# Performance work log

Hardware: AMD Instinct MI355X
Metric: run time of the kernel (lower is better)

## Reference

```python
import jax, jax.numpy as jnp
from jax import lax

D_MODEL = 1024
BATCH = 16
SEQ = 256
DEPTH = 2
DEC_BATCH = 8
DEC_SEQ = 2048
PAST_LEN = 256

GRID_W = 64
EPS = 1e-6
MLA_HEADS = 4
Q_LORA = 384
KV_LORA = 256
QK_NOPE = 128
QK_ROPE = 64
V_HEAD = 128
MLA_WIDTH = MLA_HEADS * V_HEAD
ROPE_BASE = 10000.0
Q_BLOCK = 128
LRU_WIDTH = 512
LRU_BLOCKS = 4
LRU_BLOCK = LRU_WIDTH // LRU_BLOCKS
CONV_W = 4
CONV_LEFT = 2
LRU_C = 8.0
IN_COLS = Q_LORA + KV_LORA + QK_ROPE + 2 * LRU_WIDTH
IN_SPLITS = (Q_LORA, Q_LORA + KV_LORA, Q_LORA + KV_LORA + QK_ROPE, Q_LORA + KV_LORA + QK_ROPE + LRU_WIDTH)
POOL_WINDOWS = (2, 4, 8, 16)
POOL_GROUP = D_MODEL // len(POOL_WINDOWS)
PEER_HEADS = 8
N_KEYS = 128
N_EXPERTS = N_KEYS * N_KEYS
PEER_DKEY = 256
PEER_TOPK = 16
PEER_CHUNK = 128


def rmsnorm(x, g):
    xf = x.astype(jnp.float32)
    y = xf * lax.rsqrt(jnp.mean(xf * xf, axis=-1, keepdims=True) + EPS)
    return (y * g.astype(jnp.float32)).astype(x.dtype)


def ada_params(cvec, w_mod, b_mod):
    m = jax.nn.silu(cvec) @ w_mod + b_mod
    return jnp.split(m[:, None, :], 6, axis=-1)


def axial_rope(n_tok):
    n_rows = n_tok // GRID_W
    rows = jnp.repeat(jnp.arange(n_rows, dtype=jnp.float32), GRID_W)
    cols = jnp.tile(jnp.arange(GRID_W, dtype=jnp.float32), n_rows)
    axis_dim = QK_ROPE // 2
    inv_freq = ROPE_BASE ** (-jnp.arange(0, axis_dim, 2, dtype=jnp.float32) / axis_dim)
    ang = jnp.concatenate([rows[:, None] * inv_freq, cols[:, None] * inv_freq], axis=-1)
    return jnp.cos(ang), jnp.sin(ang)


def apply_rope(x, cos, sin):
    xf = x.astype(jnp.float32)
    x1, x2 = xf[..., 0::2], xf[..., 1::2]
    rot = jnp.stack([x1 * cos - x2 * sin, x1 * sin + x2 * cos], axis=-1)
    return rot.reshape(x.shape).astype(x.dtype)


def mla_attention(q_nope, q_rope, k_nope, k_rope, v):
    B, Sq, H, _ = q_nope.shape
    nb = Sq // Q_BLOCK
    scale = (QK_NOPE + QK_ROPE) ** -0.5

    def to_blocks(t):
        return jnp.moveaxis(t.reshape(B, nb, Q_BLOCK, *t.shape[2:]), 1, 0)

    def one_block(qs):
        qn, qr = qs
        s = (jnp.einsum('bqhd,bkhd->bhqk', qn, k_nope).astype(jnp.float32)
             + jnp.einsum('bqhd,bkd->bhqk', qr, k_rope).astype(jnp.float32)) * scale
        p = jax.nn.softmax(s, axis=-1).astype(v.dtype)
        return jnp.einsum('bhqk,bkhd->bqhd', p, v)

    out = lax.map(one_block, (to_blocks(q_nope), to_blocks(q_rope)))
    return jnp.moveaxis(out, 0, 1).reshape(B, Sq, H * V_HEAD)


def depthwise_conv(x, w, b):
    S = x.shape[1]
    xp = jnp.pad(x, ((0, 0), (CONV_LEFT, CONV_W - 1 - CONV_LEFT), (0, 0)))
    y = xp[:, 0:S] * w[0]
    for k in range(1, CONV_W):
        y = y + xp[:, k:k + S] * w[k]
    return y + b


def rglru_coeffs(x, w_r, b_r, w_i, b_i, lam):
    B, S, _ = x.shape
    xf = x.astype(jnp.float32)
    xb = xf.reshape(B, S, LRU_BLOCKS, LRU_BLOCK)
    r = jax.nn.sigmoid(jnp.einsum('bsnc,ncd->bsnd', xb, w_r.astype(jnp.float32)).reshape(B, S, LRU_WIDTH) + b_r)
    i = jax.nn.sigmoid(jnp.einsum('bsnc,ncd->bsnd', xb, w_i.astype(jnp.float32)).reshape(B, S, LRU_WIDTH) + b_i)
    log_a = -LRU_C * r * jax.nn.softplus(-lam.astype(jnp.float32))
    a = jnp.exp(log_a)
    bx = jnp.sqrt(-jnp.expm1(2.0 * log_a)) * (i * xf)
    return a, bx


def linear_scan(a, bx, h0, reverse):
    def combine(l, r):
        a_l, b_l = l
        a_r, b_r = r
        return a_l * a_r, a_r * b_l + b_r
    A, Bc = lax.associative_scan(combine, (a, bx), axis=1, reverse=reverse)
    return A * h0[:, None, :] + Bc


def attn_lru_mixer(h, w_in, g_q, w_uq, g_kv, w_ukv, conv_w, conv_b, w_rg, b_rg, w_ig, b_ig, lam, w_o, ctx=None):
    B, S, _ = h.shape
    cq, ckv, krope, ux, ug = jnp.split(h @ w_in, IN_SPLITS, axis=-1)
    q = (rmsnorm(cq, g_q) @ w_uq).reshape(B, S, MLA_HEADS, QK_NOPE + QK_ROPE)
    q_nope, q_rope = q[..., :QK_NOPE], q[..., QK_NOPE:]
    ckv = rmsnorm(ckv, g_kv)
    if ctx is None:
        ckv_keys, krope_keys = ckv, krope
    else:
        ctx_ckv, ctx_krope, ctx_lru = ctx
        cos, sin = axial_rope(S)
        q_rope = apply_rope(q_rope, cos[:, None, :], sin[:, None, :])
        ckv_keys = jnp.concatenate([ctx_ckv.astype(ckv.dtype), ckv], axis=1)
        krope_keys = jnp.concatenate([ctx_krope.astype(krope.dtype), apply_rope(krope, cos, sin)], axis=1)
    Sk = ckv_keys.shape[1]
    kv = (ckv_keys @ w_ukv).reshape(B, Sk, MLA_HEADS, QK_NOPE + V_HEAD)
    attn = mla_attention(q_nope, q_rope, kv[..., :QK_NOPE], krope_keys, kv[..., QK_NOPE:])
    xc = depthwise_conv(ux, conv_w, conv_b)
    a_f, b_f = rglru_coeffs(xc, w_rg[0], b_rg[0], w_ig[0], b_ig[0], lam[0])
    a_b, b_b = rglru_coeffs(xc, w_rg[1], b_rg[1], w_ig[1], b_ig[1], lam[1])
    if ctx is None:
        h0_f = jnp.zeros((B, LRU_WIDTH), jnp.float32)
        h0_b = jnp.zeros((B, LRU_WIDTH), jnp.float32)
    else:
        h0_f = ctx_lru[:, 0].astype(jnp.float32)
        h0_b = ctx_lru[:, 1].astype(jnp.float32)
    h_f = linear_scan(a_f, b_f, h0_f, reverse=False)
    h_b = linear_scan(a_b, b_b, h0_b, reverse=True)
    rec = ((h_f + h_b) * jax.nn.gelu(ug.astype(jnp.float32))).astype(attn.dtype)
    out = jnp.concatenate([attn, rec], axis=-1) @ w_o
    if ctx is None:
        return out, (ckv, krope, jnp.stack([h_f[:, -1], h_b[:, 0]], axis=1))
    return out, None


def pool_mixer(h, w_pool, s_pool):
    B, S, _ = h.shape
    hf = h.astype(jnp.float32)
    cs = jnp.pad(jnp.cumsum(hf, axis=1), ((0, 0), (1, 0), (0, 0)))
    t = jnp.arange(S)
    outs = []
    for g, w in enumerate(POOL_WINDOWS):
        lo = jnp.clip(t - w // 2, 0, S)
        hi = jnp.clip(t + w - w // 2, 0, S)
        csg = cs[..., g * POOL_GROUP:(g + 1) * POOL_GROUP]
        mean = (csg[:, hi] - csg[:, lo]) / (hi - lo).astype(jnp.float32)[None, :, None]
        outs.append(mean - hf[..., g * POOL_GROUP:(g + 1) * POOL_GROUP])
    d = jnp.stack(outs, axis=2)
    y = jnp.einsum('bsgc,gcd->bsgd', d, w_pool.astype(jnp.float32)).reshape(B, S, D_MODEL)
    return (y * s_pool).astype(h.dtype)


def peer_ffn(h, w_q, sub_keys, u, v):
    B, S, D = h.shape
    xs = h.reshape((B * S) // PEER_CHUNK, PEER_CHUNK, D)
    half = PEER_DKEY // 2

    def chunk(xc):
        q = (xc @ w_q).reshape(PEER_CHUNK, PEER_HEADS, 2, half)
        s = jnp.einsum('thpc,hpnc->thpn', q, sub_keys).astype(jnp.float32)
        sv, si = lax.top_k(s, PEER_TOPK)
        cand = sv[..., 0, :, None] + sv[..., 1, None, :]
        cidx = si[..., 0, :, None] * N_KEYS + si[..., 1, None, :]
        fv, fi = lax.top_k(cand.reshape(PEER_CHUNK, PEER_HEADS, PEER_TOPK * PEER_TOPK), PEER_TOPK)
        eidx = jnp.take_along_axis(cidx.reshape(PEER_CHUNK, PEER_HEADS, PEER_TOPK * PEER_TOPK), fi, axis=-1)
        gates = jax.nn.softmax(fv, axis=-1)
        ue = jnp.take(u, eidx, axis=0)
        ve = jnp.take(v, eidx, axis=0)
        act = jax.nn.gelu(jnp.einsum('thkd,td->thk', ue, xc).astype(jnp.float32))
        return jnp.einsum('thk,thkd->td', (gates * act).astype(xc.dtype), ve)

    return lax.map(chunk, xs).reshape(B, S, D)


def setup_inputs(seed: int = 0) -> dict:
    key = jax.random.key(seed)
    ks = iter(jax.random.split(key, 64))

    def nrm(shape, s):
        return jax.random.normal(next(ks), shape, jnp.float32) * s

    def gain(n):
        return 1.0 + nrm((n,), 0.05)

    def lam_init():
        a_c = jax.random.uniform(next(ks), (2, LRU_WIDTH), jnp.float32, 0.9, 0.999)
        a = a_c ** (1.0 / LRU_C)
        return jnp.log(a) - jnp.log1p(-a)

    d_in = D_MODEL ** -0.5
    inp = {}
    inp['x_prompt'] = nrm((BATCH, SEQ, D_MODEL), 1.0)
    inp['x_sample'] = nrm((DEC_BATCH, DEC_SEQ, D_MODEL), 1.0)
    inp['cache_ckv_l0'] = nrm((DEC_BATCH, PAST_LEN, KV_LORA), 1.0)
    inp['cache_krope_l0'] = nrm((DEC_BATCH, PAST_LEN, QK_ROPE), 1.0)
    inp['state_lru_l0'] = nrm((DEC_BATCH, 2, LRU_WIDTH), 0.5)
    inp['c'] = nrm((DEC_BATCH, D_MODEL), 1.0)
    inp['c_ctx'] = nrm((D_MODEL,), 1.0)
    inp['w_mod_l0'] = nrm((D_MODEL, 6 * D_MODEL), 0.5 * d_in)
    inp['b_mod_l0'] = nrm((6 * D_MODEL,), 0.01)
    inp['w_mod_l1'] = nrm((D_MODEL, 6 * D_MODEL), 0.5 * d_in)
    inp['b_mod_l1'] = nrm((6 * D_MODEL,), 0.01)
    inp['g_mix_l0'] = gain(D_MODEL)
    inp['g_ffn_l0'] = gain(D_MODEL)
    inp['g_mix_l1'] = gain(D_MODEL)
    inp['g_ffn_l1'] = gain(D_MODEL)
    inp['w_in_l0'] = nrm((D_MODEL, IN_COLS), d_in)
    inp['g_q_l0'] = gain(Q_LORA)
    inp['w_uq_l0'] = nrm((Q_LORA, MLA_HEADS * (QK_NOPE + QK_ROPE)), Q_LORA ** -0.5)
    inp['g_kv_l0'] = gain(KV_LORA)
    inp['w_ukv_l0'] = nrm((KV_LORA, MLA_HEADS * (QK_NOPE + V_HEAD)), KV_LORA ** -0.5)
    inp['conv_w_l0'] = nrm((CONV_W, LRU_WIDTH), CONV_W ** -0.5)
    inp['conv_b_l0'] = nrm((LRU_WIDTH,), 0.01)
    inp['w_rg_l0'] = nrm((2, LRU_BLOCKS, LRU_BLOCK, LRU_BLOCK), LRU_BLOCK ** -0.5)
    inp['b_rg_l0'] = nrm((2, LRU_WIDTH), 0.01)
    inp['w_ig_l0'] = nrm((2, LRU_BLOCKS, LRU_BLOCK, LRU_BLOCK), LRU_BLOCK ** -0.5)
    inp['b_ig_l0'] = nrm((2, LRU_WIDTH), 0.01)
    inp['lam_l0'] = lam_init()
    inp['w_o_l0'] = nrm((MLA_WIDTH + LRU_WIDTH, D_MODEL), (MLA_WIDTH + LRU_WIDTH) ** -0.5)
    inp['w_pool_l1'] = nrm((len(POOL_WINDOWS), POOL_GROUP, POOL_GROUP), POOL_GROUP ** -0.5)
    inp['s_pool_l1'] = 1.0 + nrm((D_MODEL,), 0.1)
    for l in range(DEPTH):
        inp['peer_wq_l%d' % l] = nrm((D_MODEL, PEER_HEADS * PEER_DKEY), d_in)
        inp['peer_keys_l%d' % l] = nrm((PEER_HEADS, 2, N_KEYS, PEER_DKEY // 2), (PEER_DKEY // 2) ** -0.5)
        inp['peer_u_l%d' % l] = nrm((N_EXPERTS, D_MODEL), d_in)
        inp['peer_v_l%d' % l] = nrm((N_EXPERTS, D_MODEL), PEER_HEADS ** -0.5)
    inp['g_final'] = gain(D_MODEL)
    return inp


def reference(x_prompt, x_sample, cache_ckv_l0, cache_krope_l0, state_lru_l0, c, c_ctx,
              w_mod_l0, b_mod_l0, w_mod_l1, b_mod_l1,
              g_mix_l0, g_ffn_l0, g_mix_l1, g_ffn_l1,
              w_in_l0, g_q_l0, w_uq_l0, g_kv_l0, w_ukv_l0, conv_w_l0, conv_b_l0,
              w_rg_l0, b_rg_l0, w_ig_l0, b_ig_l0, lam_l0, w_o_l0,
              w_pool_l1, s_pool_l1,
              peer_wq_l0, peer_keys_l0, peer_u_l0, peer_v_l0,
# ... rest of the reference not shown
```

## Files before the change

kernel.hip:

```cpp
#include <hip/hip_runtime.h>
#include <hip/hip_cooperative_groups.h>
#include <cstdio>
#include <cstdint>
namespace cg = cooperative_groups;


typedef unsigned short bf16_t;
typedef unsigned char u8_t;
typedef float f32x16 __attribute__((ext_vector_type(16)));
typedef float f32x2 __attribute__((ext_vector_type(2)));
typedef unsigned u32x4 __attribute__((ext_vector_type(4)));
typedef float f32x4v __attribute__((ext_vector_type(4)));

#define T_TOK 20480
#define T_CTX 4096
#define R_KEYS 22528
#define NSTAGE 19
#define NTHR 512
#define NWV 8
#define LAS __attribute__((address_space(3)))

#define XB_TMO      128
#define XB_XCNT(j)  (256  + 64 * (j))
#define XB_XSUB(j)  (1280 + 64 * (j))
// ... 4 lines not shown
#define XB_SPIN_CAP (1u << 22)
__device__ __forceinline__ unsigned xb_ld(unsigned* p)              { return __hip_atomic_load(p, __ATOMIC_RELAXED, __HIP_MEMORY_SCOPE_AGENT); }
__device__ __forceinline__ unsigned xb_add(unsigned* p, unsigned v) { return __hip_atomic_fetch_add(p, v, __ATOMIC_RELAXED, __HIP_MEMORY_SCOPE_AGENT); }
__device__ __forceinline__ unsigned xb_xcc_id() { return (unsigned)__builtin_amdgcn_s_getreg((3 << 11) | 20) & 0xFu; }
#define XB_SPIN(cond, bar) do { unsigned _sp = 0; while (cond) { __builtin_amdgcn_s_sleep(1); \
    if ((++_sp & 255u) == 0u) { if (xb_ld(&(bar)[XB_TMO])) break; if (_sp > XB_SPIN_CAP) { atomicAdd(&(bar)[XB_TMO], 1u); break; } } } } while (0)
struct XcdBarrier { unsigned* bar; unsigned x; volatile LAS unsigned* st; };
__device__ __forceinline__ XcdBarrier xcd_barrier_post(unsigned* bar, volatile LAS unsigned* st) {
    XcdBarrier b; b.bar = bar; b.x = xb_xcc_id(); b.st = st;
    if (threadIdx.x == 0) (void)xb_add(&bar[XB_XCNT(b.x)], 1u);
    return b;
}
__device__ __forceinline__ void xcd_barrier_complete(unsigned* bar, unsigned x, unsigned& nloc, unsigned& nx) {
    const unsigned G = gridDim.x * gridDim.y * gridDim.z;
    unsigned sum, cnt, mine, sp = 0u;
    for (;;) {
        sum = 0u; cnt = 0u; mine = 0u;
#pragma unroll
        for (unsigned j = 0; j < 16; ++j) { const unsigned c = xb_ld(&bar[XB_XCNT(j)]); sum += c; cnt += (c > 0u) ? 1u : 0u; mine = (j == x) ? c : mine; }
        if (sum == G) break;
        __builtin_amdgcn_s_sleep(1);
        if ((++sp & 255u) == 0u) { if (xb_ld(&bar[XB_TMO])) break; if (sp > XB_SPIN_CAP) { atomicAdd(&bar[XB_TMO], 1u); break; } }
    }
    nloc = mine > 0u ? mine : 1u; nx = cnt > 0u ? cnt : 1u;
}
__device__ __forceinline__ int tidx();
__device__ __forceinline__ void xcd_barrier(const XcdBarrier& b) {
    asm volatile("s_waitcnt vmcnt(0)" ::: "memory");
    __syncthreads();
    if (tidx() == 0) {
        unsigned* bar = b.bar;
        __builtin_amdgcn_s_waitcnt(0);
        unsigned nloc = b.st[0], nx = b.st[1];
        if (nloc == 0u) { xcd_barrier_complete(bar, b.x, nloc, nx); b.st[0] = nloc; b.st[1] = nx; }
        const unsigned old = xb_add(&bar[XB_XSUB(b.x)], 1u);
        const unsigned gen = old / nloc;
        if (old + 1u == (gen + 1u) * nloc) {
            __builtin_amdgcn_fence(__ATOMIC_RELEASE, "agent");
            asm volatile("s_waitcnt vmcnt(0)" ::: "memory");
            const unsigned og = xb_add(&bar[XB_TOP], 1u);
            const unsigned tg = og / nx;
            if (og + 1u == (tg + 1u) * nx) xb_add(&bar[XB_TOPGEN], 1u);
            else XB_SPIN(xb_ld(&bar[XB_TOPGEN]) == tg, bar);
            __builtin_amdgcn_fence(__ATOMIC_ACQUIRE, "agent");
            xb_add(&bar[XB_XGEN(b.x)], 1u);
            asm volatile("s_waitcnt vmcnt(0)" ::: "memory");
        } else {
            XB_SPIN(xb_ld(&bar[XB_XGEN(b.x)]) == gen, bar);
            __builtin_amdgcn_fence(__ATOMIC_ACQUIRE, "agent");
            asm volatile("s_waitcnt vmcnt(0)" ::: "memory");
        }
    }
    __syncthreads();
}

struct Params {
    const float *x_prompt, *x_sample, *cache_ckv, *cache_krope, *state_lru, *c, *c_ctx;
    const float *w_mod[2], *b_mod[2], *g_mix[2], *g_ffn[2];
    const float *w_in, *g_q, *w_uq, *g_kv, *w_ukv, *conv_w, *conv_b, *w_rg, *b_rg, *w_ig, *b_ig, *lam, *w_o, *w_pool, *s_pool;
    const float *peer_wq[2], *peer_keys[2], *peer_u[2], *peer_v[2];
    const float* g_final;
    float* out;
    unsigned* bar; float* mod; float* ropetab;
    bf16_t *wt_in, *wt_uq, *wt_ukv, *wt_gate, *wt_o, *wt_pool, *wt_pq[2], *keysb[2];
    u8_t *u8[2], *v8[2]; float *su[2], *sv[2];
    bf16_t *hbuf, *P, *cqn, *ckvk, *kropek, *xc, *ug, *q, *Kn, *vT, *bxb, *qp, *h3;
    float *a, *agg, *gates; int* eidx; bf16_t* xres;
    bf16_t* mix; float *zbuf, *wbuf; unsigned *hqh, *hql; float* hsc; float* spl; bf16_t* a1m;
};

extern __shared__ __attribute__((aligned(16))) unsigned char smem[];
#define WTAB_OFF (131072 + 64)
__device__ __forceinline__ int hw_wave_slot() { return (int)(__builtin_amdgcn_s_getreg(0x2804) & 63u); }
__device__ __forceinline__ void wtab_init() { if ((threadIdx.x & 63) == 0) ((volatile int*)(smem + WTAB_OFF))[hw_wave_slot()] = (int)(threadIdx.x >> 6); }
__device__ __forceinline__ int tidx() {
    const int w = __builtin_amdgcn_readfirstlane(((volatile int*)(smem + WTAB_OFF))[hw_wave_slot()]);
    return (w << 6) | (int)__builtin_amdgcn_mbcnt_hi(~0u, __builtin_amdgcn_mbcnt_lo(~0u, 0u));
}
__device__ __forceinline__ float bf2f(bf16_t v) { return __uint_as_float(((unsigned)v) << 16); }
typedef __bf16 bf16x2_t __attribute__((ext_vector_type(2)));
__device__ __forceinline__ bf16_t f2bf(float f) { return __builtin_bit_cast(unsigned short, (__bf16)f); }
__device__ __forceinline__ unsigned pack_bf16(float a, float b) { bf16x2_t v = {(__bf16)a, (__bf16)b}; return __builtin_bit_cast(unsigned, v); }
typedef unsigned u32x2 __attribute__((ext_vector_type(2)));
#define DPP_F(v, ctrl) __int_as_float(__builtin_amdgcn_update_dpp(0, __float_as_int(v), ctrl, 0xf, 0xf, true))
__device__ __forceinline__ float wave_sum(float v) {
    v += DPP_F(v, 0xB1); v += DPP_F(v, 0x4E); v += DPP_F(v, 0x141); v += DPP_F(v, 0x128);
    u32x2 r = __builtin_amdgcn_permlane16_swap(__float_as_uint(v), __float_as_uint(v), false, false);
    v = __uint_as_float(r[0]) + __uint_as_float(r[1]);
    r = __builtin_amdgcn_permlane32_swap(__float_as_uint(v), __float_as_uint(v), false, false);
    return __uint_as_float(r[0]) + __uint_as_float(r[1]);
}
__device__ __forceinline__ float wave_max(float v) {
    v = fmaxf(v, DPP_F(v, 0xB1)); v = fmaxf(v, DPP_F(v, 0x4E)); v = fmaxf(v, DPP_F(v, 0x141)); v = fmaxf(v, DPP_F(v, 0x128));
    u32x2 r = __builtin_amdgcn_permlane16_swap(__float_as_uint(v), __float_as_uint(v), false, false);
    v = fmaxf(__uint_as_float(r[0]), __uint_as_float(r[1]));
    r = __builtin_amdgcn_permlane32_swap(__float_as_uint(v), __float_as_uint(v), false, false);
    return fmaxf(__uint_as_float(r[0]), __uint_as_float(r[1]));
}
__device__ __forceinline__ float gelu_tanh(float x) {
    const float u = 0.7978845608028654f * (x + 0.044715f * x * x * x);
    const float e = __expf(2.f * u);
    const float th = 1.f - 2.f / (e + 1.f);
    return 0.5f * x * (1.f + th);
}
__device__ __forceinline__ float sigmoidf_(float x) { return 1.f / (1.f + __expf(-x)); }
__device__ __forceinline__ float silu_(float x) { return x / (1.f + __expf(-x)); }

struct TokInfo { int smp, b, s, S, mi, keyrow; };
__device__ __forceinline__ TokInfo tokinfo(int T) {
    TokInfo t;
    if (T < T_CTX) { t.smp = 0; t.b = T >> 8; t.s = T & 255; t.S = 256; t.mi = 0; t.keyrow = T; }
    else { const int u = T - T_CTX; t.smp = 1; t.b = u >> 11; t.s = u & 2047; t.S = 2048; t.mi = 1 + t.b; t.keyrow = T_CTX + t.b * 2304 + 256 + t.s; }
    return t;
}
__device__ __forceinline__ const float* x_in_row(const Params& p, int T) { return T < T_CTX ? p.x_prompt + (size_t)T * 1024 : p.x_sample + (size_t)(T - T_CTX) * 1024; }
__device__ __forceinline__ const float* modv(const Params& p, int l, int mi, int j) { return p.mod + ((size_t)(l * 9 + mi) * 6 + j) * 1024; }

__device__ __forceinline__ void unpack8(const uint4 r, float (&f)[8]) {
    f[0] = __uint_as_float(r.x << 16); f[1] = __uint_as_float(r.x & 0xffff0000u);
    f[2] = __uint_as_float(r.y << 16); f[3] = __uint_as_float(r.y & 0xffff0000u);
    f[4] = __uint_as_float(r.z << 16); f[5] = __uint_as_float(r.z & 0xffff0000u);
    f[6] = __uint_as_float(r.w << 16); f[7] = __uint_as_float(r.w & 0xffff0000u);
}

namespace pg8 {
typedef short bf16x8 __attribute__((ext_vector_type(8)));
typedef float f32x4 __attribute__((ext_vector_type(4)));
constexpr int BM = 256, BK = 64, HALF = 128, HTB = HALF * BK * 2  , STAGE_BYTES = 8 * HTB;
__device__ __forceinline__ int lds_byte(int r, int c) { const int st = (r >> 4) * 2 + (c >> 5), rr = r & 15, cc = c & 31, ob = rr * 64 + cc * 2; return st * 1024 + (ob ^ (((ob >> 9) & 1) << 5)); }
__device__ __forceinline__ void stage_rc(int b, int& R, int& C) { const int st = b / 1024, sb = b % 1024, swz = sb ^ (((sb >> 9) & 1) << 5); R = (st >> 1) * 16 + swz / 64; C = (st & 1) * 32 + (swz % 64) / 2; }
__device__ __forceinline__ int perm32(int rho) { const int n = rho >> 4, i = rho & 15; return 8 * (i >> 2) + 4 * n + (i & 3); }
struct Unit { int pm, pn; const char* A; const char* B; };
template <class Epi, class Sched, bool ALIGN_EPI, bool SP2>
__device__ __forceinline__ void gemm_phase(LAS unsigned char* lds, const int lda, const int ldb, const int K, const Sched& S, const Epi& E) {
    __builtin_amdgcn_sched_barrier(0);
    const int tid = tidx(), wid = __builtin_amdgcn_readfirstlane(tid >> 6), lane = tid & 63, wr = wid >> 2, wc = wid & 3, fr = lane & 15, fq = lane >> 4;
    const int nt = K / BK;
    unsigned voffA[2], voffB[2];
#pragma unroll
    for (int i = 0; i < 2; ++i) { int R, C; stage_rc(tid * 16 + i * 8192, R, C); const int Rb = Epi::PERM ? ((R & ~31) + perm32(R & 31)) : R;
        voffA[i] = (unsigned)(R * lda + C) * 2u; voffB[i] = (unsigned)(Rb * ldb + C) * 2u; }
    const size_t kstep = (size_t)(BK * 2);
    const size_t hstepA = (size_t)HALF * lda * 2, hstepB = (size_t)HALF * ldb * 2;
    const unsigned ldsw = (unsigned)wid * 1024u;
    const int aoff = lds_byte(wr * 64 + fr, fq * 8), boff = lds_byte(wc * 32 + fr, fq * 8);
#define PG8_SA(b, h) (((b) * 2 + (h)) * HTB)
#define PG8_SB(b, h) ((4 + (b) * 2 + (h)) * HTB)
#define PG8_STAGE(bufoff, gbase, voff) do { _Pragma("unroll") for (int _i = 0; _i < 2; ++_i) \
        __builtin_amdgcn_global_load_lds((const unsigned*)((const char*)(gbase) + (voff)[_i]), (LAS unsigned*)(lds + (bufoff) + ldsw + _i * 8192), 16, 0, 0); } while (0)
#define PG8_LDA(dst, b, h) do { _Pragma("unroll") for (int m = 0; m < 4; ++m) _Pragma("unroll") for (int k = 0; k < 2; ++k) dst[m][k] = *(const LAS bf16x8*)(lds + PG8_SA(b, h) + aoff + m * 2048 + k * 1024); } while (0)
#define PG8_LDB(dst, b, h) do { _Pragma("unroll") for (int n = 0; n < 2; ++n) _Pragma("unroll") for (int k = 0; k < 2; ++k) dst[n][k] = *(const LAS bf16x8*)(lds + PG8_SB(b, h) + boff + n * 2048 + k * 1024); } while (0)
#define PG8_MMA(ai, bj, At, Bt) do { __builtin_amdgcn_s_setprio(1); _Pragma("unroll") for (int m = 0; m < 4; ++m) _Pragma("unroll") for (int n = 0; n < 2; ++n) _Pragma("unroll") for (int k = 0; k < 2; ++k) \
        acc[ai][bj][m][n] = __builtin_amdgcn_mfma_f32_16x16x32_bf16(Bt[n][k], At[m][k], acc[ai][bj][m][n], 0, 0, 0); __builtin_amdgcn_s_setprio(0); } while (0)
#define PG8_WAIT_V(n) asm volatile("s_waitcnt vmcnt(" #n ")" ::: "memory")
#define PG8_WAIT_L(n) asm volatile("s_waitcnt lgkmcnt(" #n ")" ::: "memory")
#define PG8_BAR __builtin_amdgcn_s_barrier()
#define PG8_SCHED __builtin_amdgcn_sched_barrier(0)
    Unit cur, nxt; int ui = 0;
    if (!S.next(0, cur)) return;
    f32x4 acc[2][2][4][2];
#pragma unroll
    for (int a = 0; a < 2; ++a)
#pragma unroll
        for (int b = 0; b < 2; ++b)
#pragma unroll
            for (int m = 0; m < 4; ++m)
// ... 208 lines not shown
#pragma unroll
    for (int j = 0; j < 8; ++j) w[j] = pack_bf16(tile[(kq + 2 * j) * 65 + n] * scl, tile[(kq + 2 * j + 1) * 65 + n] * scl);
    uint4* d = (uint4*)(dst + (size_t)(n0 + n) * lddst + k0 + kq);
    d[0] = make_uint4(w[0], w[1], w[2], w[3]); d[1] = make_uint4(w[4], w[5], w[6], w[7]);
}
__device__ __forceinline__ void tr_item(const Params& p, int t) {
    if (t < NT_IN) { tr_tile(p.w_in, 1728, 1728, p.wt_in, 1024, (t % 16) * 64, (t / 16) * 64); return; } t -= NT_IN;
    if (t < NT_UQ) { tr_tile(p.w_uq, 768, 768, p.wt_uq, 384, (t % 6) * 64, (t / 6) * 64, 0.07216878364870322f * 1.4426950408889634f  ); return; } t -= NT_UQ;
    if (t < NT_UKV) {
        const int n0 = (t / 4) * 64, h = n0 >> 8, kv = (n0 >> 7) & 1, nn = kv * 512 + h * 128 + (n0 & 127);
        tr_tile(p.w_ukv, 1024, 1024, p.wt_ukv + ((ptrdiff_t)nn - n0) * 256, 256, (t % 4) * 64, n0); return; } t -= NT_UKV;
    if (t < NT_O) { tr_tile(p.w_o, 1024, 1024, p.wt_o, 1024, (t % 16) * 64, (t / 16) * 64); return; } t -= NT_O;
    if (t < NT_POOL) { const int g = t >> 4, tt = t & 15; tr_tile(p.w_pool + (size_t)g * 65536, 256, 256, p.wt_pool + (size_t)g * 65536, 256, (tt & 3) * 64, (tt >> 2) * 64); return; } t -= NT_POOL;
    if (t < NT_PQ) { tr_tile(p.peer_wq[0], 2048, 2048, p.wt_pq[0], 1024, (t % 16) * 64, (t / 16) * 64); return; } t -= NT_PQ;
    tr_tile(p.peer_wq[1], 2048, 2048, p.wt_pq[1], 1024, (t % 16) * 64, (t / 16) * 64);
}

__device__ void st_prologue(const Params& p) {
    const int tid = tidx(), lane = tid & 63, wid = tid >> 6;
    const int n_items = N_ADA + N_TR / 2 + N_CONV_ITEMS + N_FP8_ITEMS;
    for (int item = blockIdx.x; item < n_items; item += gridDim.x) {
        if (item < N_ADA) {
            float* svec = (float*)smem;
            float* red = (float*)(smem + 9 * 4096);
            __syncthreads();
            for (int i = tid; i < 9 * 1024; i += NTHR) { const int bc = i >> 10, k = i & 1023; const float cv = bc == 0 ? p.c_ctx[k] : p.c[(size_t)(bc - 1) * 1024 + k]; svec[i] = silu_(cv); }
            __syncthreads();
            const int cidx = item * 32 + (lane & 7) * 4, l = cidx / 6144, col = cidx % 6144, k0 = (wid * 8 + (lane >> 3)) * 16;
            const float* w = p.w_mod[l] + (size_t)k0 * 6144 + col;
            float acc[9][4];
#pragma unroll
            for (int b = 0; b < 9; ++b) { acc[b][0] = 0.f; acc[b][1] = 0.f; acc[b][2] = 0.f; acc[b][3] = 0.f; }
#pragma unroll 8
            for (int k = 0; k < 16; ++k) {
                const float4 wv = *(const float4*)(w + (size_t)k * 6144);
#pragma unroll
                for (int b = 0; b < 9; ++b) { const float sv = svec[b * 1024 + k0 + k]; acc[b][0] += wv.x * sv; acc[b][1] += wv.y * sv; acc[b][2] += wv.z * sv; acc[b][3] += wv.w * sv; }
            }
#pragma unroll
            for (int b = 0; b < 9; ++b)
#pragma unroll
                for (int j = 0; j < 4; ++j) { float v = acc[b][j]; v += __shfl_xor(v, 8); v += __shfl_xor(v, 16); v += __shfl_xor(v, 32); acc[b][j] = v; }
            if (lane < 8) {
#pragma unroll
                for (int b = 0; b < 9; ++b)
#pragma unroll
                    for (int j = 0; j < 4; ++j) red[(wid * 9 + b) * 32 + lane * 4 + j] = acc[b][j];
            }
            __syncthreads();
            for (int i = tid; i < 9 * 32; i += NTHR) {
                const int b = i >> 5, c = i & 31;
                const int ci = item * 32 + c, ll = ci / 6144, cc = ci % 6144;
                float v = 0.f;
#pragma unroll
                for (int w8 = 0; w8 < 8; ++w8) v += red[(w8 * 9 + b) * 32 + c];
                p.mod[(size_t)(ll * 9 + b) * 6144 + cc] = v + p.b_mod[ll][cc];
            }
        } else if (item < N_ADA + N_TR / 2) {
            tr_item(p, (item - N_ADA) * 2 + (tid >> 8));
        } else if (item < N_ADA + N_TR / 2 + N_CONV_ITEMS) {
            const int base = (item - N_ADA - N_TR / 2) * 4096;
            for (int i = tid; i < 4096; i += NTHR) { const int e = base + i; if (e < NE_TOTAL) conv_elem(p, e); }
        } else {
            const int row0 = ((item - N_ADA - N_TR / 2 - N_CONV_ITEMS) * NWV + wid) * 4;
            const int tb = row0 >> 14, er0 = row0 & 16383, l = tb >> 1;
            const float* src = ((tb & 1) ? p.peer_v[l] : p.peer_u[l]) + (size_t)er0 * 1024 + lane * 16;
            u8_t* dst = ((tb & 1) ? p.v8[l] : p.u8[l]) + (size_t)er0 * 512 + lane * 8;
            float* sc = ((tb & 1) ? p.sv[l] : p.su[l]) + er0;
            f32x4v f[4][4];
#pragma unroll
            for (int r = 0; r < 4; ++r)
#pragma unroll
                for (int j = 0; j < 4; ++j) f[r][j] = __builtin_nontemporal_load((const f32x4v*)(src + (size_t)r * 1024 + 4 * j));
#pragma unroll
            for (int r = 0; r < 4; ++r) {
                float am = 0.f, sq = 0.f;
#pragma unroll
                for (int j = 0; j < 4; ++j) {
                    am = fmaxf(fmaxf(am, fmaxf(fabsf(f[r][j][0]), fabsf(f[r][j][1]))), fmaxf(fabsf(f[r][j][2]), fabsf(f[r][j][3])));
                    sq += (f[r][j][0] * f[r][j][0] + f[r][j][1] * f[r][j][1]) + (f[r][j][2] * f[r][j][2] + f[r][j][3] * f[r][j][3]);
                }
                unsigned w[2]; float scale;
                if (tb & 1) {
                    am = wave_max(am);
                    scale = am > 0.f ? am * (1.f / 6.f) : 1.f; const float inv = am > 0.f ? 6.f / am : 1.f;
#pragma unroll
                    for (int j = 0; j < 2; ++j) {
                        unsigned pk = 0u;
                        pk = __builtin_amdgcn_cvt_scalef32_pk_fp4_f32(pk, f[r][2 * j][0] * inv, f[r][2 * j][1] * inv, 1.0f, 0);
                        pk = __builtin_amdgcn_cvt_scalef32_pk_fp4_f32(pk, f[r][2 * j][2] * inv, f[r][2 * j][3] * inv, 1.0f, 1);
                        pk = __builtin_amdgcn_cvt_scalef32_pk_fp4_f32(pk, f[r][2 * j + 1][0] * inv, f[r][2 * j + 1][1] * inv, 1.0f, 2);
                        pk = __builtin_amdgcn_cvt_scalef32_pk_fp4_f32(pk, f[r][2 * j + 1][2] * inv, f[r][2 * j + 1][3] * inv, 1.0f, 3);
                        w[j] = pk;
                    }
                } else {
                    sq = wave_sum(sq);
                    const float rms = sqrtf(sq * (1.f / 1024.f));
                    scale = rms > 0.f ? 0.3352f * rms : 1.f; const float inv = 1.f / scale;
#pragma unroll
                    for (int j = 0; j < 2; ++j) {
                        unsigned pk = 0u;
#pragma unroll
                        for (int i = 0; i < 8; ++i) {
                            const float x = f[r][2 * j + (i >> 2)][i & 3] * inv;
                            const int q = (int)fminf(fmaxf(rintf(x), -8.f), 7.f);
                            pk |= ((unsigned)q & 15u) << (4 * i);
                        }
                        w[j] = pk;
                    }
                }
                *(uint2*)(dst + (size_t)r * 512) = make_uint2(w[0], w[1]);
                if (lane == 0) sc[r] = scale;
            }
        }
    }
}

template <int FIRST>
__device__ void st_resnorm(const Params& p, int l) {
    const int lane = tidx() & 63, wid = tidx() >> 6, stride = gridDim.x * NWV;
    for (int T0 = blockIdx.x * NWV + wid; T0 < T_TOK; T0 += 2 * stride) {
        float4 xa[2][4]; uint4 xb[2][2]; uint4 ma[2][2];
#pragma unroll
        for (int u = 0; u < 2; ++u) {
            const int T = min(T0 + u * stride, T_TOK - 1);
            const uint4* mp = (const uint4*)(p.mix + (size_t)T * 1024 + lane * 16);
            if (FIRST) { const float* x0 = x_in_row(p, T) + lane * 16;
#pragma unroll
                for (int j = 0; j < 4; ++j) xa[u][j] = *(const float4*)(x0 + 4 * j); }
            else { const uint4* xp = (const uint4*)(p.xres + (size_t)T * 1024 + lane * 16); xb[u][0] = xp[0]; xb[u][1] = xp[1]; }
            ma[u][0] = mp[0]; ma[u][1] = mp[1];
        }
#pragma unroll
        for (int u = 0; u < 2; ++u) {
            const int T = T0 + u * stride;
            if (T < T_TOK) {
                const TokInfo ti = tokinfo(T);
                bf16_t* xr = p.xres + (size_t)T * 1024 + lane * 16;
                const float* gt = modv(p, l, ti.mi, 2) + lane * 16;
                float x0v[16];
                if (FIRST) {
#pragma unroll
                    for (int j = 0; j < 4; ++j) { x0v[4 * j] = xa[u][j].x; x0v[4 * j + 1] = xa[u][j].y; x0v[4 * j + 2] = xa[u][j].z; x0v[4 * j + 3] = xa[u][j].w; }
                } else { float t8[8]; unpack8(xb[u][0], t8);
#pragma unroll
                    for (int j = 0; j < 8; ++j) x0v[j] = t8[j];
                    unpack8(xb[u][1], t8);
#pragma unroll
                    for (int j = 0; j < 8; ++j) x0v[8 + j] = t8[j]; }
                float m[16]; { float t8[8]; unpack8(ma[u][0], t8);
#pragma unroll
                    for (int j = 0; j < 8; ++j) m[j] = t8[j];
                    unpack8(ma[u][1], t8);
#pragma unroll
                    for (int j = 0; j < 8; ++j) m[8 + j] = t8[j]; }
                float v[16]; float ss = 0.f;
#pragma unroll
                for (int j = 0; j < 4; ++j) {
                    float4 g = *(const float4*)(gt + 4 * j);
                    if (!FIRST) { const float4 sp = *(const float4*)(p.s_pool + lane * 16 + 4 * j); g.x *= sp.x; g.y *= sp.y; g.z *= sp.z; g.w *= sp.w; }
                    v[4 * j] = x0v[4 * j] + g.x * m[4 * j]; v[4 * j + 1] = x0v[4 * j + 1] + g.y * m[4 * j + 1]; v[4 * j + 2] = x0v[4 * j + 2] + g.z * m[4 * j + 2]; v[4 * j + 3] = x0v[4 * j + 3] + g.w * m[4 * j + 3];
                }
                { uint4* xw = (uint4*)xr;
                  xw[0] = make_uint4(pack_bf16(v[0], v[1]), pack_bf16(v[2], v[3]), pack_bf16(v[4], v[5]), pack_bf16(v[6], v[7]));
                  xw[1] = make_uint4(pack_bf16(v[8], v[9]), pack_bf16(v[10], v[11]), pack_bf16(v[12], v[13]), pack_bf16(v[14], v[15])); }
#pragma unroll
                for (int j = 0; j < 16; ++j) ss += v[j] * v[j];
                ss = wave_sum(ss);
                const float rstd = rsqrtf(ss * (1.f / 1024.f) + 1e-6f);
                const float* sh = modv(p, l, ti.mi, 3) + lane * 16; const float* sc = modv(p, l, ti.mi, 4) + lane * 16; const float* gg = p.g_ffn[l] + lane * 16;
                float hval[16]; float hm = 0.f;
#pragma unroll
                for (int j = 0; j < 16; ++j) { hval[j] = v[j] * rstd * gg[j] * (1.f + sc[j]) + sh[j]; hm = fmaxf(hm, fabsf(hval[j])); }
                unsigned w[8];
#pragma unroll
// ... 446 lines not shown
#define CAND(i, j) __uint_as_float((__float_as_uint(PKV(top[0][i]) + PKV(top[1][j])) & 0xffffff00u) | (unsigned)((i) * 16 + (j)))
__device__ void st_peer_topk(const Params& p, int l) {
    __builtin_amdgcn_sched_barrier(0);
    const int half = tidx() >> 8, lane = tidx() & 63, wid = (tidx() >> 6) & 3, hl = lane >> 5, cl = lane & 31;
    for (int item = blockIdx.x; item < 80 * 8; item += gridDim.x) {
        const int lt = item >> 3, h = lt & 7, tm = 2 * ((lt >> 3) * 8 + (item & 7)) + half;
        const int T = tm * 128 + 32 * wid + cl;
        float top[2][16];
#pragma unroll
        for (int pp = 0; pp < 2; ++pp) {
            f32x16 acc[4][1];
            gemm_acc<4, 1, 1, 4>(p.keysb[l] + (size_t)(h * 2 + pp) * 128 * 128, 128, p.qp + (size_t)tm * 128 * 2048 + h * 256 + pp * 128, 2048, 128, acc);
#pragma unroll
            for (int i = 0; i < 4; ++i) {
                __builtin_amdgcn_sched_barrier(0);
                float g[16];
#pragma unroll
                for (int r = 0; r < 16; ++r) {
                    const int n = ACC_ROW(4, 0, i, r, hl);
                    g[r] = __uint_as_float((__float_as_uint(acc[i][0][r]) & 0xffffff80u) | (unsigned)n);
                }
                sort16(g);
                if (i == 0) {
#pragma unroll
                    for (int r = 0; r < 16; ++r) top[pp][r] = g[r];
                } else merge_top16(top[pp], g);
            }
            __builtin_amdgcn_sched_barrier(0);
            float oth[16];
#pragma unroll
            for (int i = 0; i < 16; ++i) oth[i] = __shfl_xor(top[pp][i], 32);
            merge_top16(top[pp], oth);
        }
        __builtin_amdgcn_sched_barrier(0);
        float fv[16], t2[16];
#pragma unroll
        for (int j = 0; j < 16; ++j) fv[j] = CAND(0, j);
        t2[15] = -INFINITY;
#pragma unroll
        for (int i = 1; i < 16; ++i) t2[i - 1] = CAND(i, 0);
        merge_top16(fv, t2);
        t2[0] = CAND(1, 1); t2[1] = CAND(1, 2); t2[2] = CAND(1, 3); t2[3] = CAND(1, 4); t2[4] = CAND(1, 5); t2[5] = CAND(1, 6); t2[6] = CAND(1, 7);
        t2[7] = CAND(2, 1); t2[8] = CAND(2, 2); t2[9] = CAND(2, 3); t2[10] = CAND(2, 4); t2[11] = CAND(3, 1); t2[12] = CAND(3, 2); t2[13] = CAND(3, 3);
        t2[14] = CAND(4, 1); t2[15] = CAND(4, 2);
        sort16(t2);
        merge_top16(fv, t2);
        ins16(fv, CAND(5, 1)); ins16(fv, CAND(6, 1)); ins16(fv, CAND(7, 1));
        unsigned* tab = (unsigned*)(smem + half * 65536) + (size_t)(tidx() & 255) * 8;
#pragma unroll
        for (int k = 0; k < 4; ++k) {
            tab[k] = (__float_as_uint(top[0][4 * k]) & 127u) | ((__float_as_uint(top[0][4 * k + 1]) & 127u) << 8) | ((__float_as_uint(top[0][4 * k + 2]) & 127u) << 16) | ((__float_as_uint(top[0][4 * k + 3]) & 127u) << 24);
            tab[4 + k] = (__float_as_uint(top[1][4 * k]) & 127u) | ((__float_as_uint(top[1][4 * k + 1]) & 127u) << 8) | ((__float_as_uint(top[1][4 * k + 2]) & 127u) << 16) | ((__float_as_uint(top[1][4 * k + 3]) & 127u) << 24);
        }
        const u8_t* tabb = (const u8_t*)tab;
        int fe[16];
#pragma unroll
        for (int i = 0; i < 16; ++i) {
            const unsigned code = __float_as_uint(fv[i]) & 255u;
            fe[i] = (int)tabb[code >> 4] * 128 + (int)tabb[16 + (code & 15u)];
            fv[i] = __uint_as_float(__float_as_uint(fv[i]) & 0xffffff00u);
        }
        float sum = 0.f, ev[16];
#pragma unroll
        for (int i = 0; i < 16; ++i) { ev[i] = __expf(fv[i] - fv[0]); sum += ev[i]; }
        const float inv = 1.f / sum;
        if (hl == 0) {
            float4* gp = (float4*)(p.gates + (size_t)T * 128 + h * 16); int4* ep = (int4*)(p.eidx + (size_t)T * 128 + h * 16);
#pragma unroll
            for (int i = 0; i < 4; ++i) { gp[i] = make_float4(ev[4 * i] * inv, ev[4 * i + 1] * inv, ev[4 * i + 2] * inv, ev[4 * i + 3] * inv); ep[i] = make_int4(fe[4 * i], fe[4 * i + 1], fe[4 * i + 2], fe[4 * i + 3]); }
        }
    }
}

__device__ void st_gemm_pq(const Params& p, int l) {
    pg8::TileOrder S; S.nN = 8; S.total = 80 * 8; S.A = (const char*)p.hbuf; S.B = (const char*)p.wt_pq[l]; S.tA = (size_t)256 * 1024 * 2; S.tB = (size_t)256 * 1024 * 2;
    EpiStoreBf16 E; E.O = p.qp; E.ldc = 2048;
    pg8::gemm_phase<EpiStoreBf16, pg8::TileOrder, true, true>((LAS unsigned char*)smem, 1024, 1024, 1024, S, E);
    asm volatile("s_waitcnt vmcnt(0)" ::: "memory");
    __syncthreads();
    st_peer_topk(p, l);
}

#define GT_TPW 10
#define FP4X(dw, b) __builtin_amdgcn_cvt_scalef32_pk_f32_fp4(dw, 1.0f, b)
#define FP4B(dw, b) __builtin_amdgcn_cvt_scalef32_pk_bf16_fp4(dw, 1.0f, b)
__device__ void st_peer_gather(const Params& p, int l) {
    const int lane = tidx() & 63, wid = __builtin_amdgcn_readfirstlane(tidx() >> 6), g = lane >> 3, pc = lane & 7;
    const u8_t* U = p.u8[l]; const u8_t* V = p.v8[l]; const float* SU = p.su[l]; const float* SV = p.sv[l];
    const bool b0 = (lane & 1) != 0, b1 = (lane & 2) != 0, b2 = (lane & 4) != 0, b3 = (lane & 8) != 0;
    const int stride = gridDim.x * NWV, Tfirst = blockIdx.x * NWV + wid;
    const int ka = 16 * g + pc, kb = ka + 8;
    LAS unsigned* eo_l = (LAS unsigned*)(smem + wid * (GT_TPW * 1024));
    LAS float* zw_l = (LAS float*)(smem + wid * (GT_TPW * 1024) + GT_TPW * 512);
#pragma unroll 1
    for (int Tr = Tfirst; Tr < T_TOK; Tr += stride * GT_TPW) {
#pragma unroll
        for (int k = 0; k < GT_TPW; ++k) {
            const int T = Tr + k * stride;
            if (T < T_TOK) { const int2 e = *(const int2*)(p.eidx + (size_t)T * 128 + 2 * lane); *(LAS u32x2*)(eo_l + k * 128 + 2 * lane) = (u32x2){(unsigned)e.x * 512u, (unsigned)e.y * 512u}; }
        }
        __builtin_amdgcn_wave_barrier();
#pragma unroll 1
        for (int c = 0; c < 4; ++c) {
#pragma unroll 1
            for (int k = 0; k < GT_TPW; ++k) {
                const int T = Tr + k * stride;
                if (T >= T_TOK) break;
                u32x4 eo[4];
#pragma unroll
                for (int q = 0; q < 4; ++q) eo[q] = *(LAS const u32x4*)(eo_l + k * 128 + 16 * g + 4 * q);
                const u32x4 hh4 = *(const u32x4*)(p.hqh + (size_t)T * 128 + c * 32 + pc * 4), hl4 = *(const u32x4*)(p.hql + (size_t)T * 128 + c * 32 + pc * 4);
                u32x4 r[16];
#pragma unroll
                for (int i = 0; i < 16; ++i) r[i] = *(const u32x4*)(U + (eo[i >> 2][i & 3] + (unsigned)(c * 128 + pc * 16)));
                float za = 0.f, zb = 0.f;
                if (c > 0) { za = zw_l[k * 128 + ka]; zb = zw_l[k * 128 + kb]; }
#pragma unroll
                for (int hh = 0; hh < 2; ++hh) {
                    float d[8];
#pragma unroll
                    for (int ii = 0; ii < 8; ++ii) {
                        int ah = 0, al = 0;
#pragma unroll
                        for (int q = 0; q < 4; ++q) { ah = __builtin_amdgcn_sdot8((int)r[8 * hh + ii][q], (int)hh4[q], ah, false); al = __builtin_amdgcn_sdot8((int)r[8 * hh + ii][q], (int)hl4[q], al, false); }
                        d[ii] = (float)(ah * 16 + al);
                    }
                    float a4[4], a2[2];
#pragma unroll
                    for (int j = 0; j < 4; ++j) { const float kp = b2 ? d[j + 4] : d[j], sn = b2 ? d[j] : d[j + 4]; a4[j] = kp + DPP_F(sn, 0x141); }
#pragma unroll
                    for (int j = 0; j < 2; ++j) { const float kp = b1 ? a4[j + 2] : a4[j], sn = b1 ? a4[j] : a4[j + 2]; a2[j] = kp + DPP_F(sn, 0x4E); }
                    const float kp = b0 ? a2[1] : a2[0], sn = b0 ? a2[0] : a2[1];
                    const float z = kp + DPP_F(sn, 0xB1);
                    if (hh == 0) za += z; else zb += z;
                }
                if (c < 3) { zw_l[k * 128 + ka] = za; zw_l[k * 128 + kb] = zb; }
                else {
                    const unsigned ea = eo_l[k * 128 + ka] >> 9, eb = eo_l[k * 128 + kb] >> 9;
                    const float ga = p.gates[(size_t)T * 128 + ka], gb = p.gates[(size_t)T * 128 + kb];
                    const float hs = p.hsc[T];
                    zw_l[k * 128 + ka] = ga * gelu_tanh(za * (SU[ea] * hs)) * SV[ea];
                    zw_l[k * 128 + kb] = gb * gelu_tanh(zb * (SU[eb] * hs)) * SV[eb];
                }
            }
        }
        __builtin_amdgcn_wave_barrier();
#pragma unroll 1
        for (int c = 0; c < 4; ++c) {
#pragma unroll 1
            for (int k = 0; k < GT_TPW; ++k) {
                const int T = Tr + k * stride;
                if (T >= T_TOK) break;
                u32x4 eo[4]; f32x4v wv[4];
#pragma unroll
                for (int q = 0; q < 4; ++q) { eo[q] = *(LAS const u32x4*)(eo_l + k * 128 + 16 * g + 4 * q); wv[q] = *(LAS const f32x4v*)(zw_l + k * 128 + 16 * g + 4 * q); }
                u32x4 r[16];
#pragma unroll
                for (int i = 0; i < 16; ++i) r[i] = *(const u32x4*)(V + (eo[i >> 2][i & 3] + (unsigned)(c * 128 + pc * 16)));
                f32x2 acc2[16];
#pragma unroll
                for (int j = 0; j < 16; ++j) acc2[j] = (f32x2){0.f, 0.f};
#pragma unroll
                for (int i = 0; i < 16; ++i) {
                    const f32x2 wk2 = {wv[i >> 2][i & 3], wv[i >> 2][i & 3]};
#pragma unroll
                    for (int q = 0; q < 4; ++q) {
                        acc2[4 * q] = FP4X(r[i][q], 0) * wk2 + acc2[4 * q]; acc2[4 * q + 1] = FP4X(r[i][q], 1) * wk2 + acc2[4 * q + 1];
                        acc2[4 * q + 2] = FP4X(r[i][q], 2) * wk2 + acc2[4 * q + 2]; acc2[4 * q + 3] = FP4X(r[i][q], 3) * wk2 + acc2[4 * q + 3];
                    }
                    __builtin_amdgcn_sched_barrier(0);
                }
                float acc[32];
#pragma unroll
                for (int j = 0; j < 16; ++j) { acc[2 * j] = acc2[j].x; acc[2 * j + 1] = acc2[j].y; }
                float s1[16], s2[8], s3[4];
#pragma unroll
                for (int j = 0; j < 16; ++j) { const u32x2 rr = __builtin_amdgcn_permlane32_swap(__float_as_uint(acc[j]), __float_as_uint(acc[j + 16]), false, false); s1[j] = __uint_as_float(rr[0]) + __uint_as_float(rr[1]); }
#pragma unroll
                for (int j = 0; j < 8; ++j) { const u32x2 rr = __builtin_amdgcn_permlane16_swap(__float_as_uint(s1[j]), __float_as_uint(s1[j + 8]), false, false); s2[j] = __uint_as_float(rr[0]) + __uint_as_float(rr[1]); }
#pragma unroll
                for (int j = 0; j < 4; ++j) { const float kp = b3 ? s2[j + 4] : s2[j], sn = b3 ? s2[j] : s2[j + 4]; s3[j] = kp + DPP_F(sn, 0x128); }
                *(uint2*)(p.mix + (size_t)T * 1024 + c * 256 + pc * 32 + g * 4) = make_uint2(pack_bf16(s3[0], s3[1]), pack_bf16(s3[2], s3[3]));
            }
        }
        __builtin_amdgcn_wave_barrier();
    }
    asm volatile("s_waitcnt vmcnt(0)" ::: "memory");
#pragma unroll 1
    for (int T = Tfirst; T < T_TOK; T += stride) {
        const TokInfo ti = tokinfo(T);
        const int cb = lane * 16;
        float o16[16];
        { const uint4* op = (const uint4*)(p.mix + (size_t)T * 1024 + cb); float t8[8]; unpack8(op[0], t8);
#pragma unroll
          for (int j = 0; j < 8; ++j) o16[j] = t8[j];
          unpack8(op[1], t8);
#pragma unroll
          for (int j = 0; j < 8; ++j) o16[8 + j] = t8[j]; }
        bf16_t* xr = p.xres + (size_t)T * 1024 + cb;
        const float* gt = modv(p, l, ti.mi, 5) + cb;
        float xn[16]; float ss = 0.f;
        { const uint4* xp = (const uint4*)xr; float t8[8]; unpack8(xp[0], t8);
#pragma unroll
          for (int j = 0; j < 8; ++j) xn[j] = t8[j] + gt[j] * o16[j];
          unpack8(xp[1], t8);
#pragma unroll
          for (int j = 0; j < 8; ++j) xn[8 + j] = t8[j] + gt[8 + j] * o16[8 + j]; }
#pragma unroll
        for (int j = 0; j < 16; ++j) ss += xn[j] * xn[j];
        ss = wave_sum(ss);
        const float rstd = rsqrtf(ss * (1.f / 1024.f) + 1e-6f);
        if (l == 0) {
#pragma unroll
            for (int j = 0; j < 1; ++j) { uint4* xw = (uint4*)xr;
                xw[0] = make_uint4(pack_bf16(xn[0], xn[1]), pack_bf16(xn[2], xn[3]), pack_bf16(xn[4], xn[5]), pack_bf16(xn[6], xn[7]));
                xw[1] = make_uint4(pack_bf16(xn[8], xn[9]), pack_bf16(xn[10], xn[11]), pack_bf16(xn[12], xn[13]), pack_bf16(xn[14], xn[15])); }
            const float* sh = modv(p, 1, ti.mi, 0) + cb; const float* sc = modv(p, 1, ti.mi, 1) + cb; const float* gg = p.g_mix[1] + cb;
            unsigned w[8];
#pragma unroll
            for (int j = 0; j < 8; ++j) w[j] = pack_bf16(xn[2 * j] * rstd * gg[2 * j] * (1.f + sc[2 * j]) + sh[2 * j], xn[2 * j + 1] * rstd * gg[2 * j + 1] * (1.f + sc[2 * j + 1]) + sh[2 * j + 1]);
            uint4* dd = (uint4*)(p.h3 + (size_t)T * 1024 + cb);
            dd[0] = make_uint4(w[0], w[1], w[2], w[3]); dd[1] = make_uint4(w[4], w[5], w[6], w[7]);
        } else {
            const float* gg = p.g_final + cb;
            float* y = p.out + (size_t)T * 1024 + cb;
#pragma unroll
            for (int j = 0; j < 4; ++j) *(float4*)(y + 4 * j) = make_float4(xn[4 * j] * rstd * gg[4 * j], xn[4 * j + 1] * rstd * gg[4 * j + 1], xn[4 * j + 2] * rstd * gg[4 * j + 2], xn[4 * j + 3] * rstd * gg[4 * j + 3]);
        }
    }
}

template <int W>
__device__ __forceinline__ void pool_tok(const Params& p, int T, int ck) {
    const TokInfo ti = tokinfo(T);
    const bf16_t* base = p.h3 + (size_t)(T - ti.s) * 1024 + ck * 8;
    uint4 raw[W];
#pragma unroll
    for (int k = 0; k < W; ++k) {
        const int t2 = ti.s - W / 2 + k;
        raw[k] = (t2 >= 0 && t2 < ti.S) ? *(const uint4*)(base + (size_t)t2 * 1024) : make_uint4(0u, 0u, 0u, 0u);
    }
    float acc[8];
#pragma unroll
    for (int j = 0; j < 8; ++j) acc[j] = 0.f;
#pragma unroll
    for (int k = 0; k < W; ++k) { float f[8]; unpack8(raw[k], f);
#pragma unroll
        for (int j = 0; j < 8; ++j) acc[j] += f[j]; }
    float c[8]; unpack8(raw[W / 2], c);
    const int lo = max(ti.s - W / 2, 0), hi = min(ti.s + W / 2, ti.S);
    const float inv = 1.f / (float)(hi - lo);
    uint4 o;
    o.x = pack_bf16(acc[0] * inv - c[0], acc[1] * inv - c[1]); o.y = pack_bf16(acc[2] * inv - c[2], acc[3] * inv - c[3]);
    o.z = pack_bf16(acc[4] * inv - c[4], acc[5] * inv - c[5]); o.w = pack_bf16(acc[6] * inv - c[6], acc[7] * inv - c[7]);
    *(uint4*)(p.hbuf + (size_t)T * 1024 + ck * 8) = o;
}
__device__ void st_pool(const Params& p) {
    const int tid = tidx(), lane = tid & 63, wv = tid >> 6, g = wv & 3, ck = g * 32 + (lane & 31), tsub = (wv >> 2) * 2 + (lane >> 5);
    const int per = (T_TOK + gridDim.x - 1) / gridDim.x, Tb = blockIdx.x * per, Te = min(Tb + per, T_TOK);
    for (int T = Tb + tsub; T < Te; T += 4) {
        if (g == 0) pool_tok<2>(p, T, ck); else if (g == 1) pool_tok<4>(p, T, ck); else if (g == 2) pool_tok<8>(p, T, ck); else pool_tok<16>(p, T, ck);
    }
}

__device__ void st_gemm_pool(const Params& p) {
// ... 108 lines not shown
```

Measured before the change: 1.640 ms.

## Compute PEER value gather with int8 MFMA over offset-int4 V and int8 expert weights

The PEER V tables switch from FP4 (e2m1, max-scaled) to offset-binary int4 with RMS scaling, matching the U encoding. The per-token expert weights are quantized to int8 with a per-token scale. The weighted V accumulation then runs through i32 16x16x64 int8 MFMA, with the +8 offset subtracted using the summed weights, replacing the scalar FP4-to-f32 FMA loop and the permlane reductions. This cuts VALU work in the gather. In exchange it adds quantization error on the gate weights, spends MFMA slots on mostly-zero A operands, and needs more LDS per wave.

```diff
diff --git a/kernel.hip b/kernel.hip
--- a/kernel.hip
+++ b/kernel.hip
@@ -110,6 +110,7 @@
 __device__ __forceinline__ bf16_t f2bf(float f) { return __builtin_bit_cast(unsigned short, (__bf16)f); }
 __device__ __forceinline__ unsigned pack_bf16(float a, float b) { bf16x2_t v = {(__bf16)a, (__bf16)b}; return __builtin_bit_cast(unsigned, v); }
 typedef unsigned u32x2 __attribute__((ext_vector_type(2)));
+typedef int i32x4 __attribute__((ext_vector_type(4)));
 #define DPP_F(v, ctrl) __int_as_float(__builtin_amdgcn_update_dpp(0, __float_as_int(v), ctrl, 0xf, 0xf, true))
 __device__ __forceinline__ float wave_sum(float v) {
     v += DPP_F(v, 0xB1); v += DPP_F(v, 0x4E); v += DPP_F(v, 0x141); v += DPP_F(v, 0x128);
@@ -484,15 +485,18 @@
                 }
                 unsigned w[2]; float scale;
                 if (tb & 1) {
-                    am = wave_max(am);
-                    scale = am > 0.f ? am * (1.f / 6.f) : 1.f; const float inv = am > 0.f ? 6.f / am : 1.f;
+                    sq = wave_sum(sq);
+                    const float rms = sqrtf(sq * (1.f / 1024.f));
+                    scale = rms > 0.f ? 0.3352f * rms : 1.f; const float inv = 1.f / scale;
 #pragma unroll
                     for (int j = 0; j < 2; ++j) {
                         unsigned pk = 0u;
-                        pk = __builtin_amdgcn_cvt_scalef32_pk_fp4_f32(pk, f[r][2 * j][0] * inv, f[r][2 * j][1] * inv, 1.0f, 0);
-                        pk = __builtin_amdgcn_cvt_scalef32_pk_fp4_f32(pk, f[r][2 * j][2] * inv, f[r][2 * j][3] * inv, 1.0f, 1);
-                        pk = __builtin_amdgcn_cvt_scalef32_pk_fp4_f32(pk, f[r][2 * j + 1][0] * inv, f[r][2 * j + 1][1] * inv, 1.0f, 2);
-                        pk = __builtin_amdgcn_cvt_scalef32_pk_fp4_f32(pk, f[r][2 * j + 1][2] * inv, f[r][2 * j + 1][3] * inv, 1.0f, 3);
+#pragma unroll
+                        for (int i = 0; i < 8; ++i) {
+                            const float x = f[r][2 * j + (i >> 2)][i & 3] * inv;
+                            const int q = (int)fminf(fmaxf(rintf(x), -8.f), 7.f) + 8;
+                            pk |= (unsigned)q << (8 * (i & 3) + 4 * (i >> 2));
+                        }
                         w[j] = pk;
                     }
                 } else {
@@ -1105,6 +1109,7 @@
 }
 
 #define GT_TPW 10
+#define GT_WAVE_LDS 12288
 #define FP4X(dw, b) __builtin_amdgcn_cvt_scalef32_pk_f32_fp4(dw, 1.0f, b)
 #define FP4B(dw, b) __builtin_amdgcn_cvt_scalef32_pk_bf16_fp4(dw, 1.0f, b)
 __device__ void st_peer_gather(const Params& p, int l) {
@@ -1113,8 +1118,14 @@
     const bool b0 = (lane & 1) != 0, b1 = (lane & 2) != 0, b2 = (lane & 4) != 0, b3 = (lane & 8) != 0;
     const int stride = gridDim.x * NWV, Tfirst = blockIdx.x * NWV + wid;
     const int ka = 16 * g + pc, kb = ka + 8;
-    LAS unsigned* eo_l = (LAS unsigned*)(smem + wid * (GT_TPW * 1024));
-    LAS float* zw_l = (LAS float*)(smem + wid * (GT_TPW * 1024) + GT_TPW * 512);
+    LAS unsigned* eo_l = (LAS unsigned*)(smem + wid * GT_WAVE_LDS);
+    LAS float* zw_l = (LAS float*)(smem + wid * GT_WAVE_LDS + GT_TPW * 512);
+    LAS unsigned char* wq_l = (LAS unsigned char*)(smem + wid * GT_WAVE_LDS + GT_TPW * 1024);
+    LAS float* tsc_l = (LAS float*)(smem + wid * GT_WAVE_LDS + GT_TPW * 1152);
+    const int vj = lane & 15, vg = lane >> 4;
+    unsigned selb[4];
+#pragma unroll
+    for (int bb = 0; bb < 4; ++bb) selb[bb] = (0x0C0C0C0Cu & ~(0xFFu << (8 * (lane & 3)))) | ((unsigned)bb << (8 * (lane & 3)));
 #pragma unroll 1
     for (int Tr = Tfirst; Tr < T_TOK; Tr += stride * GT_TPW) {
 #pragma unroll
@@ -1162,8 +1173,13 @@
                     const unsigned ea = eo_l[k * 128 + ka] >> 9, eb = eo_l[k * 128 + kb] >> 9;
                     const float ga = p.gates[(size_t)T * 128 + ka], gb = p.gates[(size_t)T * 128 + kb];
                     const float hs = p.hsc[T];
-                    zw_l[k * 128 + ka] = ga * gelu_tanh(za * (SU[ea] * hs)) * SV[ea];
-                    zw_l[k * 128 + kb] = gb * gelu_tanh(zb * (SU[eb] * hs)) * SV[eb];
+                    const float wa = ga * gelu_tanh(za * (SU[ea] * hs)) * SV[ea], wb = gb * gelu_tanh(zb * (SU[eb] * hs)) * SV[eb];
+                    const float wmax = wave_max(fmaxf(fabsf(wa), fabsf(wb)));
+                    const float winv = wmax > 0.f ? 127.f / wmax : 0.f;
+                    const float qa = rintf(wa * winv), qb = rintf(wb * winv);
+                    wq_l[k * 128 + ka] = (unsigned char)(int)qa; wq_l[k * 128 + kb] = (unsigned char)(int)qb;
+                    const float qs = wave_sum(qa + qb);
+                    if (lane == 0) { tsc_l[k * 2] = wmax * (1.f / 127.f); tsc_l[k * 2 + 1] = 8.f * qs; }
                 }
             }
         }
@@ -1174,36 +1190,31 @@
             for (int k = 0; k < GT_TPW; ++k) {
                 const int T = Tr + k * stride;
                 if (T >= T_TOK) break;
-                u32x4 eo[4]; f32x4v wv[4];
-#pragma unroll
-                for (int q = 0; q < 4; ++q) { eo[q] = *(LAS const u32x4*)(eo_l + k * 128 + 16 * g + 4 * q); wv[q] = *(LAS const f32x4v*)(zw_l + k * 128 + 16 * g + 4 * q); }
-                u32x4 r[16];
-#pragma unroll
-                for (int i = 0; i < 16; ++i) r[i] = *(const u32x4*)(V + (eo[i >> 2][i & 3] + (unsigned)(c * 128 + pc * 16)));
-                f32x2 acc2[16];
-#pragma unroll
-                for (int j = 0; j < 16; ++j) acc2[j] = (f32x2){0.f, 0.f};
-#pragma unroll
-                for (int i = 0; i < 16; ++i) {
-                    const f32x2 wk2 = {wv[i >> 2][i & 3], wv[i >> 2][i & 3]};
-#pragma unroll
-                    for (int q = 0; q < 4; ++q) {
-                        acc2[4 * q] = FP4X(r[i][q], 0) * wk2 + acc2[4 * q]; acc2[4 * q + 1] = FP4X(r[i][q], 1) * wk2 + acc2[4 * q + 1];
-                        acc2[4 * q + 2] = FP4X(r[i][q], 2) * wk2 + acc2[4 * q + 2]; acc2[4 * q + 3] = FP4X(r[i][q], 3) * wk2 + acc2[4 * q + 3];
+                i32x4 acc[4];
+#pragma unroll
+                for (int a = 0; a < 4; ++a) acc[a] = (i32x4){0, 0, 0, 0};
+#pragma unroll
+                for (int hf = 0; hf < 2; ++hf) {
+                    u32x4 eo[4];
+#pragma unroll
+                    for (int q = 0; q < 4; ++q) eo[q] = *(LAS const u32x4*)(eo_l + k * 128 + 32 * vg + 16 * hf + 4 * q);
+                    const u32x4 W = *(LAS const u32x4*)(wq_l + k * 128 + 32 * vg + 16 * hf);
+                    u32x2 r[16];
+#pragma unroll
+                    for (int i = 0; i < 16; ++i) r[i] = *(const u32x2*)(V + (eo[i >> 2][i & 3] + (unsigned)(c * 128 + vj * 8)));
+#pragma unroll
+                    for (int i = 0; i < 16; ++i) {
+                        i32x4 B, A;
+                        B[0] = (int)(r[i][0] & 0x0F0F0F0Fu); B[1] = (int)((r[i][0] >> 4) & 0x0F0F0F0Fu); B[2] = (int)(r[i][1] & 0x0F0F0F0Fu); B[3] = (int)((r[i][1] >> 4) & 0x0F0F0F0Fu);
+                        const unsigned sw = __builtin_amdgcn_perm(0u, W[i >> 2], selb[i & 3]);
+#pragma unroll
+                        for (int d = 0; d < 4; ++d) A[d] = ((vj >> 2) == d) ? (int)sw : 0;
+                        acc[i & 3] = __builtin_amdgcn_mfma_i32_16x16x64_i8(A, B, acc[i & 3], 0, 0, 0);
                     }
-                    __builtin_amdgcn_sched_barrier(0);
                 }
-                float acc[32];
-#pragma unroll
-                for (int j = 0; j < 16; ++j) { acc[2 * j] = acc2[j].x; acc[2 * j + 1] = acc2[j].y; }
-                float s1[16], s2[8], s3[4];
-#pragma unroll
-                for (int j = 0; j < 16; ++j) { const u32x2 rr = __builtin_amdgcn_permlane32_swap(__float_as_uint(acc[j]), __float_as_uint(acc[j + 16]), false, false); s1[j] = __uint_as_float(rr[0]) + __uint_as_float(rr[1]); }
-#pragma unroll
-                for (int j = 0; j < 8; ++j) { const u32x2 rr = __builtin_amdgcn_permlane16_swap(__float_as_uint(s1[j]), __float_as_uint(s1[j + 8]), false, false); s2[j] = __uint_as_float(rr[0]) + __uint_as_float(rr[1]); }
-#pragma unroll
-                for (int j = 0; j < 4; ++j) { const float kp = b3 ? s2[j + 4] : s2[j], sn = b3 ? s2[j] : s2[j + 4]; s3[j] = kp + DPP_F(sn, 0x128); }
-                *(uint2*)(p.mix + (size_t)T * 1024 + c * 256 + pc * 32 + g * 4) = make_uint2(pack_bf16(s3[0], s3[1]), pack_bf16(s3[2], s3[3]));
+                const i32x4 tot = (acc[0] + acc[1]) + (acc[2] + acc[3]);
+                const float sc = tsc_l[k * 2], c8 = tsc_l[k * 2 + 1];
+                *(uint2*)(p.mix + (size_t)T * 1024 + c * 256 + vj * 16 + vg * 4) = make_uint2(pack_bf16(((float)tot[0] - c8) * sc, ((float)tot[1] - c8) * sc), pack_bf16(((float)tot[2] - c8) * sc, ((float)tot[3] - c8) * sc));
             }
         }
         __builtin_amdgcn_wave_barrier();
```

New measurement: 1.594 ms. -2.8%, faster.
